# Kernel optimization log

Hardware: AMD Instinct MI355X
Metric: run time of the kernel (lower is better)

Reference implementation:

```python
import jax, jax.numpy as jnp
from jax import lax

D_MODEL = 1024
BATCH = 8
SEQ = 4096
DEPTH = 4

GRID_W = 64
CTX_LEN = 256
EPS = 1e-6

CHUNK = 128
A_GROUPS = 4
A_GROUP_DIM = 128
A_WIDTH = A_GROUPS * A_GROUP_DIM
HEAD_DIM = 64
B_Q_HEADS = 8
B_KV_HEADS = 2
B_GQA = B_Q_HEADS // B_KV_HEADS
B_WIDTH = B_Q_HEADS * HEAD_DIM
KV_WIDTH = B_KV_HEADS * HEAD_DIM
WINDOW = 128
BLOCK = 128
ROPE_THETA = 10000.0
AB_SIZES = (A_WIDTH, A_WIDTH, A_WIDTH, B_WIDTH, KV_WIDTH, KV_WIDTH, B_WIDTH)
AB_IN = 3 * A_WIDTH + 2 * B_WIDTH + 2 * KV_WIDTH
AB_MIX = A_WIDTH + B_WIDTH
AB_K_OFF = 3 * A_WIDTH + B_WIDTH

C_WIDTH = D_MODEL
C_HEADS = 4
C_BLOCK = C_WIDTH // C_HEADS
CONV_W = 4
CONV_LEFT = 2
LRU_C = 8.0

N_EVEN = (DEPTH + 1) // 2
N_ODD = DEPTH // 2


def _split(p, sizes):
    outs, off = [], 0
    for s in sizes:
        outs.append(p[..., off:off + s])
        off += s
    return outs


def rmsnorm(x, g):
    xf = x.astype(jnp.float32)
    y = xf * lax.rsqrt(jnp.mean(xf * xf, axis=-1, keepdims=True) + EPS)
    return (y * g).astype(x.dtype)


def group_layernorm(v, g, b):
    vf = v.astype(jnp.float32)
    mu = jnp.mean(vf, axis=-1, keepdims=True)
    var = jnp.mean(jnp.square(vf - mu), axis=-1, keepdims=True)
    return ((vf - mu) * lax.rsqrt(var + EPS) * g + b).astype(v.dtype)


def axial_rope(L):
    rows = L // GRID_W
    r, col = jnp.meshgrid(jnp.arange(rows), jnp.arange(GRID_W), indexing="ij")
    r = r.reshape(-1).astype(jnp.float32)
    col = col.reshape(-1).astype(jnp.float32)
    n_freq = HEAD_DIM // 4
    inv_freq = ROPE_THETA ** (-jnp.arange(n_freq, dtype=jnp.float32) / n_freq)
    ang = jnp.concatenate([r[:, None] * inv_freq, col[:, None] * inv_freq], axis=-1)
    return jnp.cos(ang), jnp.sin(ang)


def apply_rope(x, cos, sin):
    half = HEAD_DIM // 2
    x1, x2 = x[..., :half], x[..., half:]
    c, s = cos[None, :, None, :], sin[None, :, None, :]
    return jnp.concatenate([x1 * c - x2 * s, x2 * c + x1 * s], axis=-1).astype(x.dtype)


def chunk_gmlp(u, v, ln_g, ln_b, w_s, b_s):
    bsz, L, _ = u.shape
    n = L // CHUNK
    v = group_layernorm(v.reshape(bsz, L, A_GROUPS, A_GROUP_DIM),
                        ln_g.reshape(A_GROUPS, A_GROUP_DIM), ln_b.reshape(A_GROUPS, A_GROUP_DIM))
    v = v.reshape(bsz, n, CHUNK, A_GROUPS, A_GROUP_DIM)
    sv = jnp.einsum("gpq,bnqgd->bnpgd", w_s, v) + b_s.T[None, None, :, :, None]
    return u * sv.reshape(bsz, L, A_WIDTH)


def _sink_logits(sink, bsz, nq):
    s = sink.reshape(B_KV_HEADS, B_GQA).astype(jnp.float32)[None, :, :, None, None]
    return jnp.broadcast_to(s, (bsz, B_KV_HEADS, B_GQA, nq, 1))


def window_attention(q, k, v, k_c, v_c, sink):
    bsz, L, _, _ = q.shape
    Lc = k_c.shape[1]
    n = L // BLOCK
    q = q.reshape(bsz, L, B_KV_HEADS, B_GQA, HEAD_DIM) * (HEAD_DIM ** -0.5)
    pad = ((0, 0), (BLOCK, BLOCK), (0, 0), (0, 0))
    k_pad = jnp.pad(k, pad)
    v_pad = jnp.pad(v, pad)
    s_sink = _sink_logits(sink, bsz, BLOCK)

    def block(j):
        start = j * BLOCK
        qb = lax.dynamic_slice_in_dim(q, start, BLOCK, axis=1)
        kb = lax.dynamic_slice_in_dim(k_pad, start, 3 * BLOCK, axis=1)
        vb = lax.dynamic_slice_in_dim(v_pad, start, 3 * BLOCK, axis=1)
        s_loc = jnp.einsum("bqkgd,bskd->bkgqs", qb, kb).astype(jnp.float32)
        qpos = start + jnp.arange(BLOCK)
        kpos = start - BLOCK + jnp.arange(3 * BLOCK)
        valid = (jnp.abs(qpos[:, None] - kpos[None, :]) <= WINDOW) & (kpos[None, :] >= 0) & (kpos[None, :] < L)
        s_loc = jnp.where(valid, s_loc, -1e30)
        s_ctx = jnp.einsum("bqkgd,bskd->bkgqs", qb, k_c).astype(jnp.float32)
        p = jax.nn.softmax(jnp.concatenate([s_sink, s_ctx, s_loc], axis=-1), axis=-1)
        p_ctx = p[..., 1:1 + Lc].astype(v.dtype)
        p_loc = p[..., 1 + Lc:].astype(v.dtype)
        return (jnp.einsum("bkgqs,bskd->bqkgd", p_ctx, v_c)
                + jnp.einsum("bkgqs,bskd->bqkgd", p_loc, vb))

    out = lax.map(block, jnp.arange(n))
    return out.transpose(1, 0, 2, 3, 4, 5).reshape(bsz, L, B_WIDTH)


def context_attention(q_c, k_c, v_c, sink):
    bsz, Lc, _, _ = q_c.shape
    q_c = q_c.reshape(bsz, Lc, B_KV_HEADS, B_GQA, HEAD_DIM) * (HEAD_DIM ** -0.5)
    s = jnp.einsum("bqkgd,bskd->bkgqs", q_c, k_c).astype(jnp.float32)
    p = jax.nn.softmax(jnp.concatenate([_sink_logits(sink, bsz, Lc), s], axis=-1), axis=-1)
    out = jnp.einsum("bkgqs,bskd->bqkgd", p[..., 1:].astype(v_c.dtype), v_c)
    return out.reshape(bsz, Lc, B_WIDTH)


def even_mixer(h, hc, w_in, ln_g, ln_b, w_s, b_s, sink, w_out, cos, sin, need_ctx):
    bsz, L, _ = h.shape
    Lc = hc.shape[1]
    u, v, ga, q, k, vv, gb = _split(h @ w_in, AB_SIZES)
    ya = chunk_gmlp(jax.nn.gelu(u), jax.nn.gelu(v), ln_g, ln_b, w_s, b_s) * jax.nn.silu(ga)
    if need_ctx:
        uc, vc, gac, qc, kc, vvc, gbc = _split(hc @ w_in, AB_SIZES)
    else:
        kc, vvc = _split(hc @ w_in[:, AB_K_OFF:AB_K_OFF + 2 * KV_WIDTH], (KV_WIDTH, KV_WIDTH))
    kc = kc.reshape(bsz, Lc, B_KV_HEADS, HEAD_DIM)
    vvc = vvc.reshape(bsz, Lc, B_KV_HEADS, HEAD_DIM)
    q = apply_rope(q.reshape(bsz, L, B_Q_HEADS, HEAD_DIM), cos, sin)
    k = apply_rope(k.reshape(bsz, L, B_KV_HEADS, HEAD_DIM), cos, sin)
    vv = vv.reshape(bsz, L, B_KV_HEADS, HEAD_DIM)
    yb = window_attention(q, k, vv, kc, vvc, sink) * jax.nn.silu(gb)
    y = jnp.concatenate([ya, yb], axis=-1) @ w_out
    if not need_ctx:
        return y, None
    yac = chunk_gmlp(jax.nn.gelu(uc), jax.nn.gelu(vc), ln_g, ln_b, w_s, b_s) * jax.nn.silu(gac)
    ybc = context_attention(qc.reshape(bsz, Lc, B_Q_HEADS, HEAD_DIM), kc, vvc, sink) * jax.nn.silu(gbc)
    yc = jnp.concatenate([yac, ybc], axis=-1) @ w_out
    return y, yc


def depthwise_conv(z, w, b):
    ch = z.shape[-1]
    out = lax.conv_general_dilated(z, w[:, None, :], window_strides=(1,),
                                   padding=[(CONV_LEFT, CONV_W - 1 - CONV_LEFT)],
                                   dimension_numbers=("NWC", "WIO", "NWC"),
                                   feature_group_count=ch)
    return out + b


def rglru_coeffs(z, w_a, b_a, w_i, b_i, lam):
    bsz, L, _ = z.shape
    zb = z.reshape(bsz, L, C_HEADS, C_BLOCK)
    r = jax.nn.sigmoid((jnp.einsum("blhi,hij->blhj", zb, w_a).reshape(bsz, L, C_WIDTH) + b_a).astype(jnp.float32))
    ig = jax.nn.sigmoid((jnp.einsum("blhi,hij->blhj", zb, w_i).reshape(bsz, L, C_WIDTH) + b_i).astype(jnp.float32))
    log_a = -LRU_C * r * jax.nn.softplus(-lam.astype(jnp.float32))
    a = jnp.exp(log_a)
    bx = jnp.sqrt(-jnp.expm1(2.0 * log_a)) * (ig * z.astype(jnp.float32))
    return a, bx


def linear_scan(a, b, h0, reverse):
    if reverse:
        a, b = jnp.flip(a, axis=1), jnp.flip(b, axis=1)

    def combine(e1, e2):
        a1, b1 = e1
        a2, b2 = e2
        return a1 * a2, a2 * b1 + b2

    a_cum, b_cum = lax.associative_scan(combine, (a, b), axis=1)
    h = a_cum * h0[:, None, :] + b_cum
    if reverse:
        h = jnp.flip(h, axis=1)
    return h


def odd_mixer(h, hc, w_in, conv_w, conv_b, w_a, b_a, w_i, b_i, lam, w_out, need_ctx):
    bsz = h.shape[0]
    xr, g = _split(h @ w_in, (C_WIDTH, C_WIDTH))
    if need_ctx:
        xr_c, g_c = _split(hc @ w_in, (C_WIDTH, C_WIDTH))
    else:
        xr_c = hc @ w_in[:, :C_WIDTH]
    z = depthwise_conv(xr, conv_w, conv_b)
    z_c = depthwise_conv(xr_c, conv_w, conv_b)
    h_lat = None
    h_ctx = None
    for d, reverse in ((0, False), (1, True)):
        a_c, b_c = rglru_coeffs(z_c, w_a[d], b_a[d], w_i[d], b_i[d], lam[d])
        s_c = linear_scan(a_c, b_c, jnp.zeros((bsz, C_WIDTH), jnp.float32), reverse)
        h0 = s_c[:, 0] if reverse else s_c[:, -1]
        a_l, b_l = rglru_coeffs(z, w_a[d], b_a[d], w_i[d], b_i[d], lam[d])
        s_l = linear_scan(a_l, b_l, h0, reverse)
        h_lat = s_l if h_lat is None else h_lat + s_l
        if need_ctx:
            h_ctx = s_c if h_ctx is None else h_ctx + s_c
    y = (h_lat.astype(h.dtype) * jax.nn.silu(g)) @ w_out
    if not need_ctx:
        return y, None
    yc = (h_ctx.astype(hc.dtype) * jax.nn.silu(g_c)) @ w_out
    return y, yc


def setup_inputs(seed: int = 0) -> dict:
    key = jax.random.key(seed)
    ks = jax.random.split(key, 32)
    n = jax.random.normal
    f32 = jnp.float32
    d = D_MODEL
    u_lam = jax.random.uniform(ks[22], (N_ODD, 2, C_WIDTH), f32, minval=0.9, maxval=0.999)
    a0 = u_lam ** (1.0 / LRU_C)
    return {
        "x": n(ks[0], (BATCH, SEQ, d), f32),
        "c": n(ks[1], (BATCH, d), f32),
        "ctx": n(ks[2], (BATCH, CTX_LEN, d), f32),
        "c_ctx": n(ks[3], (d,), f32),
        "norm_g": 1.0 + 0.02 * n(ks[4], (DEPTH, d), f32),
        "w_mod": n(ks[5], (DEPTH, d, 3 * d), f32) * (0.5 * d ** -0.5),
        "b_mod": 0.02 * n(ks[6], (DEPTH, 3 * d), f32),
        "ab_w_in": n(ks[7], (N_EVEN, d, AB_IN), f32) * d ** -0.5,
        "a_ln_g": 1.0 + 0.02 * n(ks[8], (N_EVEN, A_WIDTH), f32),
        "a_ln_b": 0.02 * n(ks[9], (N_EVEN, A_WIDTH), f32),
        "a_w_s": n(ks[10], (N_EVEN, A_GROUPS, CHUNK, CHUNK), f32) * CHUNK ** -0.5,
        "a_b_s": 1.0 + 0.02 * n(ks[11], (N_EVEN, A_GROUPS, CHUNK), f32),
        "b_sink": 0.5 * n(ks[12], (N_EVEN, B_Q_HEADS), f32),
        "ab_w_out": n(ks[13], (N_EVEN, AB_MIX, d), f32) * AB_MIX ** -0.5,
        "c_w_in": n(ks[14], (N_ODD, d, 2 * C_WIDTH), f32) * d ** -0.5,
        "c_conv_w": n(ks[15], (N_ODD, CONV_W, C_WIDTH), f32) * CONV_W ** -0.5,
        "c_conv_b": 0.02 * n(ks[16], (N_ODD, C_WIDTH), f32),
        "c_w_a": n(ks[17], (N_ODD, 2, C_HEADS, C_BLOCK, C_BLOCK), f32) * C_BLOCK ** -0.5,
        "c_b_a": 0.02 * n(ks[18], (N_ODD, 2, C_WIDTH), f32),
        "c_w_i": n(ks[19], (N_ODD, 2, C_HEADS, C_BLOCK, C_BLOCK), f32) * C_BLOCK ** -0.5,
        "c_b_i": 0.02 * n(ks[20], (N_ODD, 2, C_WIDTH), f32),
        "c_lam": jnp.log(a0) - jnp.log1p(-a0),
        "c_w_out": n(ks[21], (N_ODD, C_WIDTH, d), f32) * C_WIDTH ** -0.5,
        "final_g": 1.0 + 0.02 * n(ks[23], (d,), f32),
    }


def reference(x, c, ctx, c_ctx, norm_g, w_mod, b_mod, ab_w_in, a_ln_g, a_ln_b, a_w_s, a_b_s, b_sink,
              ab_w_out, c_w_in, c_conv_w, c_conv_b, c_w_a, c_b_a, c_w_i, c_b_i, c_lam, c_w_out, final_g):
    L = x.shape[1]
    cos, sin = axial_rope(L)
    silu_c = jax.nn.silu(c)
    silu_cc = jax.nn.silu(c_ctx)
# ... rest of the reference not shown
```

## Files before the change

### kernel.hip

```cpp
#include <hip/hip_runtime.h>
#include <hip/hip_cooperative_groups.h>
#include <stdint.h>
#include <stdio.h>
namespace cg = cooperative_groups;

#ifndef COOP
#define COOP 1
#endif

typedef unsigned short bf16_t;
typedef __attribute__((ext_vector_type(8))) short bf16x8;
typedef __attribute__((ext_vector_type(16))) float f32x16;
typedef __attribute__((ext_vector_type(4))) unsigned int u32x4;
typedef __attribute__((ext_vector_type(2))) unsigned int u32x2;

constexpr int DM = 1024;
constexpr int NBATCH = 8;
constexpr int SEQL = 4096;
constexpr int LCTX = 256;
constexpr int NL = NBATCH * SEQL;
constexpr int NC = NBATCH * LCTX;
constexpr int NR = NL + NC;
constexpr int SMEM_BYTES = 72 * 1024;
constexpr int NTHREADS = 256;
// ... 182 lines not shown
      float h3 = v[i].w * rstd * g.w * (1.f + sc.w) + sh.w;
      u32x2 pk;
      pk.x = pack2(h0, h1);
      pk.y = pack2(h2, h3);
      *(u32x2*)(p.hbuf + (size_t)R * 1024 + k4 * 4) = pk;
      if (layer == 0) ((float4*)(p.xbuf + (size_t)R * 1024))[k4] = v[i];
    }
  }
}

__device__ void phase_final(const Params& p) {
  const int tid = otid();
  const int lane = tid & 63;
  const int gw = blockIdx.x * 4 + (tid >> 6);
  const int nw = gridDim.x * 4;
  for (int R = gw; R < NL; R += nw) {
    const float* src = p.xbuf + (size_t)R * 1024;
    float4 v[4];
#pragma unroll
    for (int i = 0; i < 4; ++i) v[i] = ((const float4*)src)[lane + 64 * i];
    float ss = 0.f;
#pragma unroll
    for (int i = 0; i < 4; ++i) ss += v[i].x * v[i].x + v[i].y * v[i].y + v[i].z * v[i].z + v[i].w * v[i].w;
    ss = wave_sum(ss);
    const float rstd = rsqrtf(ss * (1.f / 1024.f) + 1e-6f);
#pragma unroll
    for (int i = 0; i < 4; ++i) {
      const int k4 = lane + 64 * i;
      float4 g = ((const float4*)p.final_g)[k4];
      float4 o;
      o.x = v[i].x * rstd * g.x;
      o.y = v[i].y * rstd * g.y;
      o.z = v[i].z * rstd * g.z;
      o.w = v[i].w * rstd * g.w;
      ((float4*)(p.out + (size_t)R * 1024))[k4] = o;
    }
  }
}

constexpr int GS = 72;

__device__ __forceinline__ u32x4 add_bf16x8(u32x4 a, u32x4 b) {
  u32x4 r;
  r.x = pack2(lo_bf(a.x) + lo_bf(b.x), hi_bf(a.x) + hi_bf(b.x));
  r.y = pack2(lo_bf(a.y) + lo_bf(b.y), hi_bf(a.y) + hi_bf(b.y));
  r.z = pack2(lo_bf(a.z) + lo_bf(b.z), hi_bf(a.z) + hi_bf(b.z));
  r.w = pack2(lo_bf(a.w) + lo_bf(b.w), hi_bf(a.w) + hi_bf(b.w));
  return r;
}

template <int AMODE, class Epi>
__device__ void gemm_phase(const bf16_t* __restrict__ A0, const bf16_t* __restrict__ A1,
                           const bf16_t* __restrict__ Bt, int Mtiles, int Ntiles, char* smem, Epi epi) {
  bf16_t* As = (bf16_t*)smem;
  bf16_t* Bs = As + 128 * GS;
  const int tid = otid(), lane = tid & 63, w = tid >> 6;
  const int wm = w >> 1, wn = w & 1;
  const int r = lane & 31, h = lane >> 5;
  const int lrow = tid >> 3, kc = tid & 7;
  const int total = Mtiles * Ntiles;
  for (int tile = blockIdx.x; tile < total; tile += gridDim.x) {
    const int mt = tile / Ntiles, nt = tile % Ntiles;
    const int m0 = mt * 128, n0 = nt * 128;
    const size_t aoff = (size_t)(m0 + lrow) * 1024 + kc * 8;
    const bf16_t* bp = Bt + (size_t)(n0 + lrow) * 1024 + kc * 8;
    u32x4 ra[4], ra1[4], rb[4];
#pragma unroll
    for (int i = 0; i < 4; ++i) {
      ra[i] = *(const u32x4*)(A0 + aoff + (size_t)i * 32 * 1024);
      if (AMODE == 1) ra1[i] = *(const u32x4*)(A1 + aoff + (size_t)i * 32 * 1024);
      rb[i] = *(const u32x4*)(bp + (size_t)i * 32 * 1024);
    }
    f32x16 acc[2][2];
#pragma unroll
    for (int mi = 0; mi < 2; ++mi)
#pragma unroll
      for (int ni = 0; ni < 2; ++ni) acc[mi][ni] = zero16();
    for (int kt = 0; kt < 16; ++kt) {
      __syncthreads();
#pragma unroll
      for (int i = 0; i < 4; ++i) {
        u32x4 av = ra[i];
        if (AMODE == 1) av = add_bf16x8(av, ra1[i]);
        *(u32x4*)(As + (lrow + 32 * i) * GS + kc * 8) = av;
        *(u32x4*)(Bs + (lrow + 32 * i) * GS + kc * 8) = rb[i];
      }
      __syncthreads();
      if (kt < 15) {
        const int k0 = (kt + 1) * 64;
#pragma unroll
        for (int i = 0; i < 4; ++i) {
          ra[i] = *(const u32x4*)(A0 + aoff + (size_t)i * 32 * 1024 + k0);
          if (AMODE == 1) ra1[i] = *(const u32x4*)(A1 + aoff + (size_t)i * 32 * 1024 + k0);
          rb[i] = *(const u32x4*)(bp + (size_t)i * 32 * 1024 + k0);
        }
      }
      const bf16_t* Aw = As + (wm * 64 + r) * GS + h * 8;
      const bf16_t* Bw = Bs + (wn * 64 + r) * GS + h * 8;
#pragma unroll
      for (int ks = 0; ks < 4; ++ks) {
        bf16x8 a0 = *(const bf16x8*)(Aw + ks * 16);
        bf16x8 a1 = *(const bf16x8*)(Aw + 32 * GS + ks * 16);
        bf16x8 b0 = *(const bf16x8*)(Bw + ks * 16);
        bf16x8 b1 = *(const bf16x8*)(Bw + 32 * GS + ks * 16);
        acc[0][0] = __builtin_amdgcn_mfma_f32_32x32x16_bf16(a0, b0, acc[0][0], 0, 0, 0);
        acc[0][1] = __builtin_amdgcn_mfma_f32_32x32x16_bf16(a0, b1, acc[0][1], 0, 0, 0);
        acc[1][0] = __builtin_amdgcn_mfma_f32_32x32x16_bf16(a1, b0, acc[1][0], 0, 0, 0);
        acc[1][1] = __builtin_amdgcn_mfma_f32_32x32x16_bf16(a1, b1, acc[1][1], 0, 0, 0);
      }
    }
    epi(acc, m0 + wm * 64, n0 + wn * 64, lane);
  }
}


struct EpiEvenIn {
  EvenBufs e;
  __device__ void operator()(f32x16 (&acc)[2][2], int rb, int cb, int lane) const {
    const int r = lane & 31, h = lane >> 5;
    if (cb < 1536 || cb >= 2304) {
      bf16_t* dst;
      int c0;
      int mode;
      if (cb < 512) { dst = e.ug; c0 = cb; mode = 0; }
      else if (cb < 1024) { dst = e.vg; c0 = cb - 512; mode = 0; }
      else if (cb < 1536) { dst = e.gas; c0 = cb - 1024; mode = 1; }
      else { dst = e.gbs; c0 = cb - 2304; mode = 1; }
#pragma unroll
      for (int mi = 0; mi < 2; ++mi)
#pragma unroll
        for (int ni = 0; ni < 2; ++ni)
#pragma unroll
          for (int reg = 0; reg < 16; ++reg) {
            const int row = rb + mi * 32 + (reg & 3) + 8 * (reg >> 2) + 4 * h;
            const int col = c0 + ni * 32 + r;
            float v = acc[mi][ni][reg];
            v = (mode == 0) ? gelu_f(v) : silu_f(v);
            dst[(size_t)row * 512 + col] = f2bf(v);
          }
    } else if (cb < 2176) {
      const bool isq = cb < 2048;
      bf16_t* dst = isq ? e.qb : e.kb;
      const int c0 = isq ? (cb - 1536) : (cb - 2048);
      const int ld = isq ? 512 : 128;
      const float scale = isq ? 0.125f : 1.f;
      const bool latent = rb < NL;
      const float inv_freq = exp2f(-(float)(r & 15) * 0.8304820237218406f);
#pragma unroll
      for (int mi = 0; mi < 2; ++mi)
#pragma unroll
        for (int reg = 0; reg < 16; ++reg) {
          const int row = rb + mi * 32 + (reg & 3) + 8 * (reg >> 2) + 4 * h;
          float x1 = acc[mi][0][reg], x2 = acc[mi][1][reg];
          float o1 = x1, o2 = x2;
          if (latent) {
            const int t = row & (SEQL - 1);
            const float pos = (float)((r < 16) ? (t >> 6) : (t & 63));
            const float ang = pos * inv_freq;
            const float cs = __cosf(ang), sn = __sinf(ang);
            o1 = x1 * cs - x2 * sn;
            o2 = x2 * cs + x1 * sn;
          }
          dst[(size_t)row * ld + c0 + r] = f2bf(o1 * scale);
// ... 26 lines not shown
  }
};

struct EpiOddIn {
  OddBufs o;
  __device__ void operator()(f32x16 (&acc)[2][2], int rb, int cb, int lane) const {
    const int r = lane & 31, h = lane >> 5;
    const bool isg = cb >= 1024;
    bf16_t* dst = isg ? o.sg : o.xr;
    const int c0 = isg ? cb - 1024 : cb;
#pragma unroll
    for (int mi = 0; mi < 2; ++mi)
#pragma unroll
      for (int ni = 0; ni < 2; ++ni)
#pragma unroll
        for (int reg = 0; reg < 16; ++reg) {
          const int row = rb + mi * 32 + (reg & 3) + 8 * (reg >> 2) + 4 * h;
          const int col = c0 + ni * 32 + r;
          float v = acc[mi][ni][reg];
          if (isg) v = silu_f(v);
          dst[(size_t)row * 1024 + col] = f2bf(v);
        }
  }
};

struct EpiOut {
  float* xbuf;
  const float* mods_l;
  __device__ void operator()(f32x16 (&acc)[2][2], int rb, int cb, int lane) const {
    const int r = lane & 31, h = lane >> 5;
    const int bidx = (rb < NL) ? (rb >> 12) : 8;
    const float* gate = mods_l + (size_t)bidx * 3072 + 2048;
#pragma unroll
    for (int ni = 0; ni < 2; ++ni) {
      const int col = cb + ni * 32 + r;
      const float gv = gate[col];
#pragma unroll
      for (int mi = 0; mi < 2; ++mi)
#pragma unroll
        for (int reg = 0; reg < 16; ++reg) {
          const int row = rb + mi * 32 + (reg & 3) + 8 * (reg >> 2) + 4 * h;
          float* px = xbuf + (size_t)row * 1024 + col;
          *px = *px + gv * acc[mi][ni][reg];
        }
    }
  }
};

constexpr int AS = 72;

__device__ void attn_item(const Params& p, const EvenBufs& e, int item, char* smem, int ei) {
  bf16_t* Ks = (bf16_t*)smem;
  bf16_t* Vs = Ks + 64 * AS;
  const int tid = otid(), lane = tid & 63, w = tid >> 6;
  const int r = lane & 31, h = lane >> 5;
  int b, hq, start, R0;
  bool isctx;
  if (item < 2048) {
    b = item >> 8;
    hq = (item >> 5) & 7;
    const int qblk = item & 31;
    start = qblk * 128;
    R0 = b * SEQL + start;
    isctx = false;
  } else {
    const int it = item - 2048;
    b = it >> 4;
    hq = (it >> 1) & 7;
    start = (it & 1) * 128;
    R0 = NL + b * LCTX + start;
    isctx = true;
  }
  const int kvh = hq >> 2;
  const int qrow = R0 + w * 32 + r;
  bf16x8 qf[4];
#pragma unroll
  for (int s = 0; s < 4; ++s) qf[s] = *(const bf16x8*)(e.qb + (size_t)qrow * 512 + hq * 64 + s * 16 + h * 8);
  float m = p.b_sink[ei * 8 + hq], l = 1.f;
  f32x16 o[2];
  o[0] = zero16();
  o[1] = zero16();
  const int nblk = isctx ? 4 : 10;
  for (int kb = 0; kb < nblk; ++kb) {
    int krow0, kpos0 = 0, vstride;
    const bf16_t* vt;
    bool local = false;
    if (kb < 4) {
      krow0 = NL + b * LCTX + kb * 64;
      vt = e.vtc + (size_t)((b * 2 + kvh) * 64) * LCTX + kb * 64;
      vstride = LCTX;
    } else {
      kpos0 = start - 128 + (kb - 4) * 64;
      if (kpos0 < 0 || kpos0 >= SEQL) continue;
      krow0 = b * SEQL + kpos0;
      vt = e.vtl + (size_t)((b * 2 + kvh) * 64) * SEQL + kpos0;
      vstride = SEQL;
      local = true;
    }
    __syncthreads();
#pragma unroll
    for (int i = 0; i < 2; ++i) {
      const int c = tid + 256 * i;
      const int rr = c >> 3, cc = c & 7;
      *(u32x4*)(Ks + rr * AS + cc * 8) = *(const u32x4*)(e.kb + (size_t)(krow0 + rr) * 128 + kvh * 64 + cc * 8);
      *(u32x4*)(Vs + rr * AS + cc * 8) = *(const u32x4*)(vt + (size_t)rr * vstride + cc * 8);
    }
    __syncthreads();
// ... 28 lines not shown
    m = mx;
    float rs = 0.f;
#pragma unroll
    for (int kt = 0; kt < 2; ++kt)
#pragma unroll
      for (int reg = 0; reg < 16; ++reg) {
        const float pv = __expf(s[kt][reg] - mx);
        rs += pv;
        s[kt][reg] = pv;
      }
    rs += __shfl_xor(rs, 32);
    l = l * alpha + rs;
#pragma unroll
    for (int dt = 0; dt < 2; ++dt)
#pragma unroll
      for (int reg = 0; reg < 16; ++reg) o[dt][reg] *= alpha;
#pragma unroll
    for (int kt = 0; kt < 2; ++kt)
#pragma unroll
      for (int sp = 0; sp < 2; ++sp) {
        union { bf16x8 v; uint32_t u[4]; } pf;
#pragma unroll
        for (int j = 0; j < 4; ++j) pf.u[j] = pack2(s[kt][8 * sp + 2 * j], s[kt][8 * sp + 2 * j + 1]);
#pragma unroll
        for (int dt = 0; dt < 2; ++dt) {
          const bf16_t* vp = Vs + (dt * 32 + r) * AS + kt * 32 + sp * 16 + 4 * h;
          union { bf16x8 v; u32x2 u[2]; } af;
          af.u[0] = *(const u32x2*)(vp);
          af.u[1] = *(const u32x2*)(vp + 8);
          o[dt] = __builtin_amdgcn_mfma_f32_32x32x16_bf16(af.v, pf.v, o[dt], 0, 0, 0);
        }
      }
  }
  const float inv = 1.f / l;
  bf16_t* ymix = p.hbuf;
#pragma unroll
  for (int dt = 0; dt < 2; ++dt)
#pragma unroll
    for (int q4 = 0; q4 < 4; ++q4) {
      const int d0 = dt * 32 + 8 * q4 + 4 * h;
      const u32x2 g = *(const u32x2*)(e.gbs + (size_t)qrow * 512 + hq * 64 + d0);
      u32x2 pk;
      pk.x = pack2(o[dt][q4 * 4 + 0] * inv * lo_bf(g.x), o[dt][q4 * 4 + 1] * inv * hi_bf(g.x));
      pk.y = pack2(o[dt][q4 * 4 + 2] * inv * lo_bf(g.y), o[dt][q4 * 4 + 3] * inv * hi_bf(g.y));
      *(u32x2*)(ymix + (size_t)qrow * 1024 + 512 + hq * 64 + d0) = pk;
    }
}

constexpr int MS = 136;

__device__ void gmlp_item(const Params& p, const EvenBufs& e, int item, char* smem, int ei) {
  bf16_t* Ws = (bf16_t*)smem;
  bf16_t* VT = Ws + 128 * MS;
  const int tid = otid(), lane = tid & 63, w = tid >> 6;
  const int r = lane & 31, h = lane >> 5;
  const int wm = w >> 1, wn = w & 1;
  const int rt = item >> 2, g = item & 3;
  const int R0 = rt * 128;
  __syncthreads();
  {
    const float4* wsrc = (const float4*)(p.a_w_s + (size_t)(ei * 4 + g) * 128 * 128);
#pragma unroll
    for (int i = 0; i < 16; ++i) {
      const int idx = tid + 256 * i;
      const int pp = idx >> 5, q4 = idx & 31;
      float4 v = wsrc[idx];
      u32x2 pk;
      pk.x = pack2(v.x, v.y);
      pk.y = pack2(v.z, v.w);
      *(u32x2*)(Ws + pp * MS + q4 * 4) = pk;
    }
  }
#pragma unroll 1
  for (int hp = 0; hp < 2; ++hp) {
    const int q = hp * 64 + (tid >> 2), qt = tid & 3;
    const bf16_t* vsrc = e.vg + (size_t)(R0 + q) * 512 + g * 128 + qt * 32;
    float xv[32];
#pragma unroll
    for (int i = 0; i < 4; ++i) {
      u32x4 u = *(const u32x4*)(vsrc + i * 8);
      xv[i * 8 + 0] = lo_bf(u.x); xv[i * 8 + 1] = hi_bf(u.x);
      xv[i * 8 + 2] = lo_bf(u.y); xv[i * 8 + 3] = hi_bf(u.y);
      xv[i * 8 + 4] = lo_bf(u.z); xv[i * 8 + 5] = hi_bf(u.z);
      xv[i * 8 + 6] = lo_bf(u.w); xv[i * 8 + 7] = hi_bf(u.w);
    }
    float sm = 0.f;
#pragma unroll
    for (int j = 0; j < 32; ++j) sm += xv[j];
    sm += __shfl_xor(sm, 1);
    sm += __shfl_xor(sm, 2);
    const float mean = sm * (1.f / 128.f);
    float sq = 0.f;
#pragma unroll
    for (int j = 0; j < 32; ++j) { float dlt = xv[j] - mean; sq += dlt * dlt; }
    sq += __shfl_xor(sq, 1);
    sq += __shfl_xor(sq, 2);
    const float rstd = rsqrtf(sq * (1.f / 128.f) + 1e-6f);
    const float* lg = p.a_ln_g + ei * 512 + g * 128 + qt * 32;
    const float* lb = p.a_ln_b + ei * 512 + g * 128 + qt * 32;
#pragma unroll
    for (int j = 0; j < 32; ++j) {
      const float val = (xv[j] - mean) * rstd * lg[j] + lb[j];
      VT[(qt * 32 + j) * MS + q] = f2bf(val);
    }
  }
  __syncthreads();
  f32x16 acc[2][2];
// ... 57 lines not shown
    float cw[4][8], cbias[8];
#pragma unroll
    for (int j = 0; j < 4; ++j) {
      const float4 w0 = *(const float4*)(p.c_conv_w + ((size_t)oi * 4 + j) * 1024 + chb);
      const float4 w1 = *(const float4*)(p.c_conv_w + ((size_t)oi * 4 + j) * 1024 + chb + 4);
      cw[j][0] = w0.x; cw[j][1] = w0.y; cw[j][2] = w0.z; cw[j][3] = w0.w;
      cw[j][4] = w1.x; cw[j][5] = w1.y; cw[j][6] = w1.z; cw[j][7] = w1.w;
    }
    {
      const float4 b0 = *(const float4*)(p.c_conv_b + oi * 1024 + chb);
      const float4 b1 = *(const float4*)(p.c_conv_b + oi * 1024 + chb + 4);
      cbias[0] = b0.x; cbias[1] = b0.y; cbias[2] = b0.z; cbias[3] = b0.w;
      cbias[4] = b1.x; cbias[5] = b1.y; cbias[6] = b1.z; cbias[7] = b1.w;
    }
    float xw[11][8];
#pragma unroll
    for (int jj = 0; jj < 11; ++jj) {
      const int t = t0 - 2 + jj;
      u32x4 u = (u32x4){0u, 0u, 0u, 0u};
      if (t >= 0 && t < Ls) u = *(const u32x4*)(xr + (size_t)(R0 - 2 + jj) * 1024 + chb);
      xw[jj][0] = lo_bf(u.x); xw[jj][1] = hi_bf(u.x);
      xw[jj][2] = lo_bf(u.y); xw[jj][3] = hi_bf(u.y);
      xw[jj][4] = lo_bf(u.z); xw[jj][5] = hi_bf(u.z);
      xw[jj][6] = lo_bf(u.w); xw[jj][7] = hi_bf(u.w);
    }
#pragma unroll
    for (int i = 0; i < 8; ++i) {
      float z[8];
#pragma unroll
      for (int e2 = 0; e2 < 8; ++e2) {
        float a = cbias[e2];
#pragma unroll
        for (int j = 0; j < 4; ++j) a += cw[j][e2] * xw[i + j][e2];
        z[e2] = a;
      }
      u32x4 pk;
      pk.x = pack2(z[0], z[1]); pk.y = pack2(z[2], z[3]);
      pk.z = pack2(z[4], z[5]); pk.w = pack2(z[6], z[7]);
      *(u32x4*)(zb + (size_t)(R0 + i) * 1024 + chb) = pk;
    }
  }
}

constexpr int ZS = 264;

template <int DIR>
__device__ void rglru_item(const Params& p, const OddBufs& ob, int item, char* smem, int oi, bool need_ctx) {
  bf16_t* Zs = (bf16_t*)smem;
  float* segA = (float*)(Zs + 128 * ZS);
  float* segB = segA + 256;
  float* carry = segB + 256;
  float* La = (float*)Zs;
  float* Gz = La + 4096;
  const int tid = otid(), lane = tid & 63, w = tid >> 6;
  const int r = lane & 31, h = lane >> 5;
  const int wm = w >> 1, wn = w & 1;
  const int b = item >> 6, cs = item & 31;
  constexpr int dir = DIR;
  const int hd = cs >> 3, j0 = (cs & 7) * 32, c0 = cs * 32;
  bf16_t* sout = dir ? ob.sb : p.hbuf;
  const bf16_t* zb = ob.sg + (size_t)NR * 1024;
  __syncthreads();
  if (tid < 32) carry[tid] = 0.f;
  bf16x8 bfr[16];
  {
    const size_t mo = ((size_t)((oi * 2 + dir) * 4 + hd)) * 65536 + (size_t)(j0 + r) * 256 + h * 8;
    const bf16_t* wsrc = (wn ? p.wgi : p.wga) + mo;
#pragma unroll
    for (int ks = 0; ks < 16; ++ks) bfr[ks] = *(const bf16x8*)(wsrc + ks * 16);
  }
  const int gch = (oi * 2 + dir) * 1024 + c0 + r;
  const float gbias = wn ? p.c_b_i[gch] : p.c_b_a[gch];
  const float spl = log1pf(__expf(-p.c_lam[gch]));
  const int sc_c = tid & 31, sc_sg = tid >> 5;
  const int lrow = tid >> 5, kc = tid & 31;

  u32x4 zt[8];
  {
    const int Rs0 = NL + b * LCTX;
    const int ti0 = dir ? 1 : 0;
    const bf16_t* src = zb + (size_t)(Rs0 + ti0 * 128 + lrow) * 1024 + hd * 256 + kc * 8;
#pragma unroll
    for (int i = 0; i < 8; ++i) zt[i] = *(const u32x4*)(src + (size_t)i * 8 * 1024);
  }
  for (int step = 0; step < 34; ++step) {
    int Rs, ti;
    bool wr;
    if (step < 2) { Rs = NL + b * LCTX; ti = dir ? 1 - step : step; wr = need_ctx; }
    else { Rs = b * SEQL; ti = dir ? 31 - (step - 2) : (step - 2); wr = true; }
    const int t0 = ti * 128;
    __syncthreads();
    {
      const bf16_t* src2 = zb + (size_t)(Rs + t0 + lrow + 64) * 1024 + hd * 256 + kc * 8;
      u32x4 z2[8];
#pragma unroll
      for (int i = 0; i < 8; ++i) z2[i] = *(const u32x4*)(src2 + (size_t)i * 8 * 1024);
#pragma unroll
      for (int i = 0; i < 8; ++i) *(u32x4*)(Zs + (lrow + 8 * i) * ZS + kc * 8) = zt[i];
#pragma unroll
      for (int i = 0; i < 8; ++i) *(u32x4*)(Zs + (lrow + 64 + 8 * i) * ZS + kc * 8) = z2[i];
    }
    __syncthreads();
    if (step + 1 < 34) {
      const int ns = step + 1;
      int nRs, nti;
      if (ns < 2) { nRs = NL + b * LCTX; nti = dir ? 1 - ns : ns; }
      else { nRs = b * SEQL; nti = dir ? 31 - (ns - 2) : (ns - 2); }
      const bf16_t* src = zb + (size_t)(nRs + nti * 128 + lrow) * 1024 + hd * 256 + kc * 8;
#pragma unroll
      for (int i = 0; i < 8; ++i) zt[i] = *(const u32x4*)(src + (size_t)i * 8 * 1024);
    }
    f32x16 acc[2];
    acc[0] = zero16();
    acc[1] = zero16();
    {
      const bf16_t* Aw = Zs + (wm * 64 + r) * ZS + h * 8;
#pragma unroll
      for (int ks = 0; ks < 16; ++ks) {
        bf16x8 a0 = *(const bf16x8*)(Aw + ks * 16);
        bf16x8 a1 = *(const bf16x8*)(Aw + 32 * ZS + ks * 16);
        acc[0] = __builtin_amdgcn_mfma_f32_32x32x16_bf16(a0, bfr[ks], acc[0], 0, 0, 0);
        acc[1] = __builtin_amdgcn_mfma_f32_32x32x16_bf16(a1, bfr[ks], acc[1], 0, 0, 0);
      }
    }
#pragma unroll
    for (int mi = 0; mi < 2; ++mi)
#pragma unroll
      for (int reg = 0; reg < 16; ++reg) {
        const int row = wm * 64 + mi * 32 + (reg & 3) + 8 * (reg >> 2) + 4 * h;
        const float sgm = sigmoid_f(acc[mi][reg] + gbias);
        if (wn == 0) acc[mi][reg] = -8.f * sgm * spl;
        else acc[mi][reg] = sgm * bf2f(Zs[row * ZS + j0 + r]);
      }
    __syncthreads();
    {
      float* dstb = wn ? Gz : La;
#pragma unroll
      for (int mi = 0; mi < 2; ++mi)
#pragma unroll
        for (int reg = 0; reg < 16; ++reg) {
          const int row = wm * 64 + mi * 32 + (reg & 3) + 8 * (reg >> 2) + 4 * h;
          dstb[row * 32 + r] = acc[mi][reg];
        }
    }
    __syncthreads();
    const int sbase = DIR ? (7 - sc_sg) * 16 : sc_sg * 16;
    const unsigned voff = (unsigned)(sbase * 1024 + c0 + sc_c);
    const bf16_t* sgp = ob.sg + (size_t)(Rs + t0) * 1024;
    bf16_t* sop = sout + (size_t)(Rs + t0) * 1024;
    const float* Lap = La + sbase * 32 + sc_c;
    const float* Gzp = Gz + sbase * 32 + sc_c;
    bf16_t sgv[16];
    if (wr) {
#pragma unroll
      for (int i = 0; i < 16; ++i) sgv[i] = sgp[voff + (DIR ? 15 - i : i) * 1024];
    }
    {
      float A = 1.f, Bv = 0.f;
      float* Law = La + sbase * 32 + sc_c;
      float* Gzw = Gz + sbase * 32 + sc_c;
#pragma unroll
      for (int i = 0; i < 16; ++i) {
        const int ro = (DIR ? 15 - i : i) * 32;
        const float la = Lap[ro];
        const float a = __expf(la);
        const float mult = __builtin_amdgcn_sqrtf(fmaf(-a, a, 1.f));
        const float bx = mult * Gzp[ro];
        Law[ro] = a;
        Gzw[ro] = bx;
        Bv = a * Bv + bx;
        A *= a;
      }
      segA[sc_sg * 32 + sc_c] = A;
      segB[sc_sg * 32 + sc_c] = Bv;
    }
    __syncthreads();
    {
      float hh = carry[(step & 1) * 32 + sc_c];
      for (int s2 = 0; s2 < sc_sg; ++s2) hh = segA[s2 * 32 + sc_c] * hh + segB[s2 * 32 + sc_c];
#pragma unroll
      for (int i = 0; i < 16; ++i) {
        const int ro = (DIR ? 15 - i : i);
        hh = Lap[ro * 32] * hh + Gzp[ro * 32];
        if (wr) sop[voff + ro * 1024] = f2bf(hh * bf2f(sgv[i]));
      }
      if (sc_sg == 7) carry[((step + 1) & 1) * 32 + sc_c] = hh;
    }
  }
}

__device__ void phase_rglru(const Params& p, char* smem, int oi, bool need_ctx) {
  const OddBufs ob = odd_bufs(p);
  for (int item = blockIdx.x; item < 512; item += gridDim.x) {
    if ((item >> 5) & 1) rglru_item<1>(p, ob, item, smem, oi, need_ctx);
    else rglru_item<0>(p, ob, item, smem, oi, need_ctx);
  }
}

#define XB_TMO      128
#define XB_XCNT(j)  (256  + 64 * (j))
#define XB_XSUB(j)  (1280 + 64 * (j))
#define XB_XGEN(j)  (2304 + 64 * (j))
#define XB_TOP      3328
#define XB_TOPGEN   3392
#define XCD_BAR_WORDS 3456
#define XB_SPIN_CAP (1u << 18)
#define LAS __attribute__((address_space(3)))

__device__ __forceinline__ unsigned xb_ld(unsigned* p)              { return __hip_atomic_load(p, __ATOMIC_RELAXED, __HIP_MEMORY_SCOPE_AGENT); }
__device__ __forceinline__ unsigned xb_add(unsigned* p, unsigned v) { return __hip_atomic_fetch_add(p, v, __ATOMIC_RELAXED, __HIP_MEMORY_SCOPE_AGENT); }
__device__ __forceinline__ unsigned xb_xcc_id() { return (unsigned)__builtin_amdgcn_s_getreg((3 << 11) | 20) & 0xFu; }
#define XB_SPIN(cond, bar) do { unsigned _sp = 0; while (cond) { __builtin_amdgcn_s_sleep(1); \
    if ((++_sp & 255u) == 0u) { if (xb_ld(&(bar)[XB_TMO])) break; if (_sp > XB_SPIN_CAP) { atomicAdd(&(bar)[XB_TMO], 1u); break; } } } } while (0)

struct XcdBarrier {
    unsigned* bar; unsigned x;
    volatile LAS unsigned* st;
};

__device__ __forceinline__ XcdBarrier xcd_barrier_post(unsigned* bar, volatile LAS unsigned* st) {
    XcdBarrier b; b.bar = bar; b.x = xb_xcc_id(); b.st = st;
    if (threadIdx.x == 0) (void)xb_add(&bar[XB_XCNT(b.x)], 1u);
    return b;
}
__device__ __forceinline__ void xcd_barrier_complete(unsigned* bar, unsigned x, unsigned& nloc, unsigned& nx) {
    const unsigned G = gridDim.x * gridDim.y * gridDim.z;
    unsigned sum, cnt, mine, sp = 0u;
    for (;;) {
        sum = 0u; cnt = 0u; mine = 0u;
#pragma unroll
        for (unsigned j = 0; j < 16; ++j) { const unsigned c = xb_ld(&bar[XB_XCNT(j)]); sum += c; cnt += (c > 0u) ? 1u : 0u; mine = (j == x) ? c : mine; }
        if (sum == G) break;
        __builtin_amdgcn_s_sleep(1);
        if ((++sp & 255u) == 0u) { if (xb_ld(&bar[XB_TMO])) break; if (sp > XB_SPIN_CAP) { atomicAdd(&bar[XB_TMO], 1u); break; } }
    }
    nloc = mine > 0u ? mine : 1u; nx = cnt > 0u ? cnt : 1u;
}

__device__ __forceinline__ void xcd_barrier(const XcdBarrier& b) {
    asm volatile("s_waitcnt vmcnt(0)" ::: "memory");
    __syncthreads();
    if (threadIdx.x == 0) {
        unsigned* bar = b.bar;
        __builtin_amdgcn_s_waitcnt(0);
        unsigned nloc = b.st[0], nx = b.st[1];
        if (nloc == 0u) { xcd_barrier_complete(bar, b.x, nloc, nx); b.st[0] = nloc; b.st[1] = nx; }
// ... 33 lines not shown

constexpr int NPHASES = 20;

__device__ void run_phase(const Params& p0, int ph, char* smem) {
  if (ph == 0) { Params p; launder(p, p0); phase0(p, smem); return; }
  if (ph == 19) { Params p; launder(p, p0); phase_final(p); return; }
  int layer, sub;
  if (ph < 5) { layer = 0; sub = ph - 1; }
  else if (ph < 10) { layer = 1; sub = ph - 5; }
  else if (ph < 14) { layer = 2; sub = ph - 10; }
  else { layer = 3; sub = ph - 14; }
  const int idx = layer >> 1;
  const bool even = (layer & 1) == 0;
  const bool need_ctx = layer < 3;
  if (sub == 0) { Params p; launder(p, p0); phase_prep(p, layer); return; }
  if (even) {
    if (sub == 1) {
      Params p; launder(p, p0);
      EpiEvenIn epi; epi.e = even_bufs(p);
      gemm_phase<0>(p.hbuf, nullptr, p.wt_in_e + (size_t)idx * 2816 * 1024, NR / 128, 22, smem, epi);
    } else if (sub == 2) {
      Params p; launder(p, p0);
      phase_even_mix(p, smem, idx);
    } else {
      Params p; launder(p, p0);
      EpiOut epi; epi.xbuf = p.xbuf; epi.mods_l = p.mods + (size_t)layer * 9 * 3072;
      gemm_phase<0>(p.hbuf, nullptr, p.wt_out_e + (size_t)idx * 1024 * 1024, NR / 128, 8, smem, epi);
    }
  } else {
    if (sub == 1) {
      Params p; launder(p, p0);
      EpiOddIn epi; epi.o = odd_bufs(p);
      gemm_phase<0>(p.hbuf, nullptr, p.wt_in_o + (size_t)idx * 2048 * 1024, NR / 128, 16, smem, epi);
    } else if (sub == 2) {
      Params p; launder(p, p0);
      phase_conv(p, idx);
    } else if (sub == 3) {
      Params p; launder(p, p0);
      phase_rglru(p, smem, idx, need_ctx);
    } else {
      Params p; launder(p, p0);
      EpiOut epi; epi.xbuf = p.xbuf; epi.mods_l = p.mods + (size_t)layer * 9 * 3072;
      const OddBufs ob = odd_bufs(p);
      gemm_phase<1>(p.hbuf, ob.sb, p.wt_out_o + (size_t)idx * 1024 * 1024, (need_ctx ? NR : NL) / 128, 8, smem, epi);
    }
  }
}

__global__ void __launch_bounds__(NTHREADS, 2) mega_kernel(Params p, int ph_lo, int ph_hi, int use_bar) {
  __shared__ __attribute__((aligned(16))) char smem[SMEM_BYTES];
  __shared__ uint4 xb_words;
  if (threadIdx.x == 0) xb_words = make_uint4(0u, 0u, 0u, 0u);
  __syncthreads();
  XcdBarrier xb;
  if (use_bar == 1) xb = xcd_barrier_post(p.bar, (volatile LAS unsigned*)&xb_words);
  for (int ph = ph_lo; ph < ph_hi; ++ph) {
    run_phase(p, ph, smem);
    if (ph + 1 < ph_hi) {
      if (use_bar == 1) xcd_barrier(xb);
      else if (use_bar == 2) cg::this_grid().sync();
    }
  }
}

extern "C" void kernel_launch(void* const* d_in, const int* in_sizes, int n_in, void* d_out, int out_size,
                              void* d_ws, size_t ws_size, hipStream_t stream) {
  static int grid_blocks = 0;
  if (!grid_blocks) {
    int dev = 0, cus = 0, per_cu = 0;
    hipGetDevice(&dev);
    hipDeviceGetAttribute(&cus, hipDeviceAttributeMultiprocessorCount, dev);
    hipOccupancyMaxActiveBlocksPerMultiprocessor(&per_cu, mega_kernel, NTHREADS, 0);
    if (per_cu < 1) per_cu = 1;
    if (per_cu > 2) per_cu = 2;
    grid_blocks = cus * per_cu;
  }
  Params p{};
  const float** fp = (const float**)&p;
  for (int i = 0; i < 24; ++i) fp[i] = (const float*)d_in[i];
  p.out = (float*)d_out;
  char* ws = (char*)d_ws;
  size_t off = 0;
  auto take = [&](size_t bytes) { char* q = ws + off; off += (bytes + 255) & ~(size_t)255; return q; };
  p.xbuf = (float*)take((size_t)NR * 1024 * 4);
  p.mods = (float*)take((size_t)4 * 9 * 3072 * 4);
  p.hbuf = (bf16_t*)take((size_t)NR * 1024 * 2);
  p.ebuf = (bf16_t*)take((size_t)NR * 3072 * 2);
  p.wt_in_e = (bf16_t*)take((size_t)2 * 2816 * 1024 * 2);
  p.wt_out_e = (bf16_t*)take((size_t)2 * 1024 * 1024 * 2);
  p.wt_in_o = (bf16_t*)take((size_t)2 * 2048 * 1024 * 2);
  p.wt_out_o = (bf16_t*)take((size_t)2 * 1024 * 1024 * 2);
  p.wga = (bf16_t*)take((size_t)16 * 65536 * 2);
  p.wgi = (bf16_t*)take((size_t)16 * 65536 * 2);
  p.bar = (unsigned*)take((size_t)XCD_BAR_WORDS * 4);
  if (off > ws_size) fprintf(stderr, "workspace too small: need %zu have %zu\n", off, ws_size);
#if COOP
  hipMemsetAsync(p.bar, 0, (size_t)XCD_BAR_WORDS * 4, stream);
  int lo = 0, hi = NPHASES, ub = 1;
  void* args[] = {&p, &lo, &hi, &ub};
  hipError_t e = hipLaunchCooperativeKernel((void*)mega_kernel, dim3(grid_blocks), dim3(NTHREADS), args, 0, stream);
  if (e != hipSuccess) fprintf(stderr, "cooperative launch failed: %s (grid %d)\n", hipGetErrorString(e), grid_blocks);
#else
  for (int ph = 0; ph < NPHASES; ++ph) mega_kernel<<<grid_blocks, NTHREADS, 0, stream>>>(p, ph, ph + 1, 0);
#endif
}
```

Before: 3.761 ms.

## Double-buffer GEMM LDS, swizzle tiles per XCD, and restructure RG-LRU staging

The GEMM phase now uses two shared-memory buffers with deeper register prefetch, so only one barrier is needed per k-step, and it maps tiles so each XCD works on a contiguous band of M rows for L2 reuse. In the RG-LRU item, the next-chunk register prefetch is shrunk and moved after the MFMA stage, the segment-combine loop is unrolled with predication, and the gate-vector loads are hoisted earlier. RG-LRU items are remapped so items that share a batch land on the same XCD. Wave indices are made scalar through readfirstlane, and the barrier state is rebuilt at each phase instead of being held live across the loop. Together these aim to cut barrier stalls and L2 misses, at the cost of more LDS and registers in the GEMM, which could reduce occupancy below two blocks per CU.

```diff
diff --git a/kernel.hip b/kernel.hip
--- a/kernel.hip
+++ b/kernel.hip
@@ -258,63 +258,98 @@
 template <int AMODE, class Epi>
 __device__ void gemm_phase(const bf16_t* __restrict__ A0, const bf16_t* __restrict__ A1,
                            const bf16_t* __restrict__ Bt, int Mtiles, int Ntiles, char* smem, Epi epi) {
-  bf16_t* As = (bf16_t*)smem;
-  bf16_t* Bs = As + 128 * GS;
-  const int tid = otid(), lane = tid & 63, w = tid >> 6;
+  constexpr int PD = (AMODE == 1) ? 1 : 2;
+  constexpr int BUF = 2 * 128 * GS;
+  bf16_t* S0 = (bf16_t*)smem;
+  const int tid = otid(), lane = tid & 63, w = __builtin_amdgcn_readfirstlane(tid >> 6);
   const int wm = w >> 1, wn = w & 1;
   const int r = lane & 31, h = lane >> 5;
   const int lrow = tid >> 3, kc = tid & 7;
   const int total = Mtiles * Ntiles;
-  for (int tile = blockIdx.x; tile < total; tile += gridDim.x) {
-    const int mt = tile / Ntiles, nt = tile % Ntiles;
+  const int woff = lrow * GS + kc * 8;
+  const int aro = (wm * 64 + r) * GS + h * 8;
+  const int bro = 128 * GS + (wn * 64 + r) * GS + h * 8;
+  const bool swz = ((gridDim.x & 7) == 0) && ((Mtiles & 7) == 0);
+  const int xcd = blockIdx.x & 7;
+  const int Mx = Mtiles >> 3;
+  const int lstart = swz ? (int)(blockIdx.x >> 3) : (int)blockIdx.x;
+  const int lstep = swz ? (int)(gridDim.x >> 3) : (int)gridDim.x;
+  const int lend = swz ? Mx * Ntiles : total;
+  for (int L = lstart; L < lend; L += lstep) {
+    int mt, nt;
+    if (swz) {
+      const int gfull = 8 * Ntiles;
+      const int mg = L / gfull, rem = L - mg * gfull;
+      const int gs = min(8, Mx - mg * 8);
+      nt = rem / gs;
+      mt = xcd * Mx + mg * 8 + (rem - nt * gs);
+    } else {
+      mt = L / Ntiles;
+      nt = L - mt * Ntiles;
+    }
     const int m0 = mt * 128, n0 = nt * 128;
     const size_t aoff = (size_t)(m0 + lrow) * 1024 + kc * 8;
+    const bf16_t* ap = A0 + aoff;
+    const bf16_t* ap1 = (AMODE == 1) ? (A1 + aoff) : A0;
     const bf16_t* bp = Bt + (size_t)(n0 + lrow) * 1024 + kc * 8;
-    u32x4 ra[4], ra1[4], rb[4];
-#pragma unroll
-    for (int i = 0; i < 4; ++i) {
-      ra[i] = *(const u32x4*)(A0 + aoff + (size_t)i * 32 * 1024);
-      if (AMODE == 1) ra1[i] = *(const u32x4*)(A1 + aoff + (size_t)i * 32 * 1024);
-      rb[i] = *(const u32x4*)(bp + (size_t)i * 32 * 1024);
-    }
+    u32x4 ra[PD][4], ra1[PD][4], rb[PD][4];
+#define G_LOAD(S, KT)                                                                              \
+    {                                                                                              \
+      _Pragma("unroll") for (int i = 0; i < 4; ++i) {                                              \
+        ra[S][i] = *(const u32x4*)(ap + (size_t)i * 32 * 1024 + (KT) * 64);                        \
+        if (AMODE == 1) ra1[S][i] = *(const u32x4*)(ap1 + (size_t)i * 32 * 1024 + (KT) * 64);     \
+        rb[S][i] = *(const u32x4*)(bp + (size_t)i * 32 * 1024 + (KT) * 64);                        \
+      }                                                                                            \
+    }
+#define L_WRITE(S, BUFI)                                                                           \
+    {                                                                                              \
+      bf16_t* dstA = S0 + (BUFI) * BUF + woff;                                                     \
+      _Pragma("unroll") for (int i = 0; i < 4; ++i) {                                              \
+        u32x4 av = ra[S][i];                                                                       \
+        if (AMODE == 1) av = add_bf16x8(av, ra1[S][i]);                                            \
+        *(u32x4*)(dstA + 32 * i * GS) = av;                                                        \
+        *(u32x4*)(dstA + 128 * GS + 32 * i * GS) = rb[S][i];                                       \
+      }                                                                                            \
+    }
+    G_LOAD(0, 0);
+    L_WRITE(0, 0);
+#pragma unroll
+    for (int s = 0; s < PD; ++s) G_LOAD(s, 1 + s);
     f32x16 acc[2][2];
 #pragma unroll
     for (int mi = 0; mi < 2; ++mi)
 #pragma unroll
       for (int ni = 0; ni < 2; ++ni) acc[mi][ni] = zero16();
-    for (int kt = 0; kt < 16; ++kt) {
-      __syncthreads();
-#pragma unroll
-      for (int i = 0; i < 4; ++i) {
-        u32x4 av = ra[i];
-        if (AMODE == 1) av = add_bf16x8(av, ra1[i]);
-        *(u32x4*)(As + (lrow + 32 * i) * GS + kc * 8) = av;
-        *(u32x4*)(Bs + (lrow + 32 * i) * GS + kc * 8) = rb[i];
-      }
-      __syncthreads();
-      if (kt < 15) {
-        const int k0 = (kt + 1) * 64;
-#pragma unroll
-        for (int i = 0; i < 4; ++i) {
-          ra[i] = *(const u32x4*)(A0 + aoff + (size_t)i * 32 * 1024 + k0);
-          if (AMODE == 1) ra1[i] = *(const u32x4*)(A1 + aoff + (size_t)i * 32 * 1024 + k0);
-          rb[i] = *(const u32x4*)(bp + (size_t)i * 32 * 1024 + k0);
+#pragma unroll 1
+    for (int kt0 = 0; kt0 < 16; kt0 += 2) {
+#pragma unroll
+      for (int u = 0; u < 2; ++u) {
+        const int kt = kt0 + u;
+        constexpr int dummy = 0; (void)dummy;
+        const int s = (PD == 2) ? u : 0;
+        __syncthreads();
+        L_WRITE(s, (u ^ 1));
+        {
+          const int ktl = (kt + 1 + PD < 16) ? (kt + 1 + PD) : 15;
+          G_LOAD(s, ktl);
+        }
+        const bf16_t* Aw = S0 + u * BUF + aro;
+        const bf16_t* Bw = S0 + u * BUF + bro;
+#pragma unroll
+        for (int ks = 0; ks < 4; ++ks) {
+          bf16x8 a0 = *(const bf16x8*)(Aw + ks * 16);
+          bf16x8 a1 = *(const bf16x8*)(Aw + 32 * GS + ks * 16);
+          bf16x8 b0 = *(const bf16x8*)(Bw + ks * 16);
+          bf16x8 b1 = *(const bf16x8*)(Bw + 32 * GS + ks * 16);
+          acc[0][0] = __builtin_amdgcn_mfma_f32_32x32x16_bf16(a0, b0, acc[0][0], 0, 0, 0);
+          acc[0][1] = __builtin_amdgcn_mfma_f32_32x32x16_bf16(a0, b1, acc[0][1], 0, 0, 0);
+          acc[1][0] = __builtin_amdgcn_mfma_f32_32x32x16_bf16(a1, b0, acc[1][0], 0, 0, 0);
+          acc[1][1] = __builtin_amdgcn_mfma_f32_32x32x16_bf16(a1, b1, acc[1][1], 0, 0, 0);
         }
       }
-      const bf16_t* Aw = As + (wm * 64 + r) * GS + h * 8;
-      const bf16_t* Bw = Bs + (wn * 64 + r) * GS + h * 8;
-#pragma unroll
-      for (int ks = 0; ks < 4; ++ks) {
-        bf16x8 a0 = *(const bf16x8*)(Aw + ks * 16);
-        bf16x8 a1 = *(const bf16x8*)(Aw + 32 * GS + ks * 16);
-        bf16x8 b0 = *(const bf16x8*)(Bw + ks * 16);
-        bf16x8 b1 = *(const bf16x8*)(Bw + 32 * GS + ks * 16);
-        acc[0][0] = __builtin_amdgcn_mfma_f32_32x32x16_bf16(a0, b0, acc[0][0], 0, 0, 0);
-        acc[0][1] = __builtin_amdgcn_mfma_f32_32x32x16_bf16(a0, b1, acc[0][1], 0, 0, 0);
-        acc[1][0] = __builtin_amdgcn_mfma_f32_32x32x16_bf16(a1, b0, acc[1][0], 0, 0, 0);
-        acc[1][1] = __builtin_amdgcn_mfma_f32_32x32x16_bf16(a1, b1, acc[1][1], 0, 0, 0);
-      }
-    }
+    }
+#undef G_LOAD
+#undef L_WRITE
     epi(acc, m0 + wm * 64, n0 + wn * 64, lane);
   }
 }
@@ -447,7 +482,7 @@
 __device__ void attn_item(const Params& p, const EvenBufs& e, int item, char* smem, int ei) {
   bf16_t* Ks = (bf16_t*)smem;
   bf16_t* Vs = Ks + 64 * AS;
-  const int tid = otid(), lane = tid & 63, w = tid >> 6;
+  const int tid = otid(), lane = tid & 63, w = __builtin_amdgcn_readfirstlane(tid >> 6);
   const int r = lane & 31, h = lane >> 5;
   int b, hq, start, R0;
   bool isctx;
@@ -582,7 +617,7 @@
 __device__ void gmlp_item(const Params& p, const EvenBufs& e, int item, char* smem, int ei) {
   bf16_t* Ws = (bf16_t*)smem;
   bf16_t* VT = Ws + 128 * MS;
-  const int tid = otid(), lane = tid & 63, w = tid >> 6;
+  const int tid = otid(), lane = tid & 63, w = __builtin_amdgcn_readfirstlane(tid >> 6);
   const int r = lane & 31, h = lane >> 5;
   const int wm = w >> 1, wn = w & 1;
   const int rt = item >> 2, g = item & 3;
@@ -746,7 +781,7 @@
   float* carry = segB + 256;
   float* La = (float*)Zs;
   float* Gz = La + 4096;
-  const int tid = otid(), lane = tid & 63, w = tid >> 6;
+  const int tid = otid(), lane = tid & 63, w = __builtin_amdgcn_readfirstlane(tid >> 6);
   const int r = lane & 31, h = lane >> 5;
   const int wm = w >> 1, wn = w & 1;
   const int b = item >> 6, cs = item & 31;
@@ -769,14 +804,16 @@
   const int sc_c = tid & 31, sc_sg = tid >> 5;
   const int lrow = tid >> 5, kc = tid & 31;
 
-  u32x4 zt[8];
+  u32x4 zt[4];
   {
     const int Rs0 = NL + b * LCTX;
     const int ti0 = dir ? 1 : 0;
     const bf16_t* src = zb + (size_t)(Rs0 + ti0 * 128 + lrow) * 1024 + hd * 256 + kc * 8;
 #pragma unroll
-    for (int i = 0; i < 8; ++i) zt[i] = *(const u32x4*)(src + (size_t)i * 8 * 1024);
-  }
+    for (int i = 0; i < 4; ++i) zt[i] = *(const u32x4*)(src + (size_t)i * 8 * 1024);
+  }
+  const int sbase = DIR ? (7 - sc_sg) * 16 : sc_sg * 16;
+  const unsigned voff = (unsigned)(sbase * 1024 + c0 + sc_c);
   for (int step = 0; step < 34; ++step) {
     int Rs, ti;
     bool wr;
@@ -785,14 +822,64 @@
     const int t0 = ti * 128;
     __syncthreads();
     {
-      const bf16_t* src2 = zb + (size_t)(Rs + t0 + lrow + 64) * 1024 + hd * 256 + kc * 8;
-      u32x4 z2[8];
-#pragma unroll
-      for (int i = 0; i < 8; ++i) z2[i] = *(const u32x4*)(src2 + (size_t)i * 8 * 1024);
-#pragma unroll
-      for (int i = 0; i < 8; ++i) *(u32x4*)(Zs + (lrow + 8 * i) * ZS + kc * 8) = zt[i];
-#pragma unroll
-      for (int i = 0; i < 8; ++i) *(u32x4*)(Zs + (lrow + 64 + 8 * i) * ZS + kc * 8) = z2[i];
+      const bf16_t* src2 = zb + (size_t)(Rs + t0 + lrow + 32) * 1024 + hd * 256 + kc * 8;
+      u32x4 z2[12];
+#pragma unroll
+      for (int i = 0; i < 12; ++i) z2[i] = *(const u32x4*)(src2 + (size_t)i * 8 * 1024);
+#pragma unroll
+      for (int i = 0; i < 4; ++i) *(u32x4*)(Zs + (lrow + 8 * i) * ZS + kc * 8) = zt[i];
+#pragma unroll
+      for (int i = 0; i < 12; ++i) *(u32x4*)(Zs + (lrow + 32 + 8 * i) * ZS + kc * 8) = z2[i];
+    }
+    const bf16_t* sgp = ob.sg + (size_t)(Rs + t0) * 1024;
+    bf16_t sgv[16];
+    if (wr) {
+#pragma unroll
+      for (int i = 0; i < 16; ++i) sgv[i] = sgp[voff + (DIR ? 15 - i : i) * 1024];
+    }
+    __syncthreads();
+    f32x16 acc[2];
+    acc[0] = zero16();
+    acc[1] = zero16();
+    {
+      const bf16_t* Aw = Zs + (wm * 64 + r) * ZS + h * 8;
+#pragma unroll
+      for (int ks = 0; ks < 16; ++ks) {
+        bf16x8 a0 = *(const bf16x8*)(Aw + ks * 16);
+        bf16x8 a1 = *(const bf16x8*)(Aw + 32 * ZS + ks * 16);
+        acc[0] = __builtin_amdgcn_mfma_f32_32x32x16_bf16(a0, bfr[ks], acc[0], 0, 0, 0);
+        acc[1] = __builtin_amdgcn_mfma_f32_32x32x16_bf16(a1, bfr[ks], acc[1], 0, 0, 0);
+      }
+    }
+    if (wn == 0) {
+#pragma unroll
+      for (int mi = 0; mi < 2; ++mi)
+#pragma unroll
+        for (int reg = 0; reg < 16; ++reg) acc[mi][reg] = -8.f * spl * sigmoid_f(acc[mi][reg] + gbias);
+    } else {
+#pragma unroll
+      for (int mi = 0; mi < 2; ++mi) {
+        float zv[16];
+#pragma unroll
+        for (int reg = 0; reg < 16; ++reg) {
+          const int row = wm * 64 + mi * 32 + (reg & 3) + 8 * (reg >> 2) + 4 * h;
+          zv[reg] = bf2f(Zs[row * ZS + j0 + r]);
+        }
+#pragma unroll
+        for (int reg = 0; reg < 16; ++reg) acc[mi][reg] = zv[reg] * sigmoid_f(acc[mi][reg] + gbias);
+        asm volatile("" ::: "memory");
+      }
+    }
+    __syncthreads();
+    {
+      float* dstb = wn ? Gz : La;
+#pragma unroll
+      for (int mi = 0; mi < 2; ++mi)
+#pragma unroll
+        for (int reg = 0; reg < 16; ++reg) {
+          const int row = wm * 64 + mi * 32 + (reg & 3) + 8 * (reg >> 2) + 4 * h;
+          dstb[row * 32 + r] = acc[mi][reg];
+        }
     }
     __syncthreads();
     if (step + 1 < 34) {
@@ -802,53 +889,11 @@
       else { nRs = b * SEQL; nti = dir ? 31 - (ns - 2) : (ns - 2); }
       const bf16_t* src = zb + (size_t)(nRs + nti * 128 + lrow) * 1024 + hd * 256 + kc * 8;
 #pragma unroll
-      for (int i = 0; i < 8; ++i) zt[i] = *(const u32x4*)(src + (size_t)i * 8 * 1024);
-    }
-    f32x16 acc[2];
-    acc[0] = zero16();
-    acc[1] = zero16();
-    {
-      const bf16_t* Aw = Zs + (wm * 64 + r) * ZS + h * 8;
-#pragma unroll
-      for (int ks = 0; ks < 16; ++ks) {
-        bf16x8 a0 = *(const bf16x8*)(Aw + ks * 16);
-        bf16x8 a1 = *(const bf16x8*)(Aw + 32 * ZS + ks * 16);
-        acc[0] = __builtin_amdgcn_mfma_f32_32x32x16_bf16(a0, bfr[ks], acc[0], 0, 0, 0);
-        acc[1] = __builtin_amdgcn_mfma_f32_32x32x16_bf16(a1, bfr[ks], acc[1], 0, 0, 0);
-      }
-    }
-#pragma unroll
-    for (int mi = 0; mi < 2; ++mi)
-#pragma unroll
-      for (int reg = 0; reg < 16; ++reg) {
-        const int row = wm * 64 + mi * 32 + (reg & 3) + 8 * (reg >> 2) + 4 * h;
-        const float sgm = sigmoid_f(acc[mi][reg] + gbias);
-        if (wn == 0) acc[mi][reg] = -8.f * sgm * spl;
-        else acc[mi][reg] = sgm * bf2f(Zs[row * ZS + j0 + r]);
-      }
-    __syncthreads();
-    {
-      float* dstb = wn ? Gz : La;
-#pragma unroll
-      for (int mi = 0; mi < 2; ++mi)
-#pragma unroll
-        for (int reg = 0; reg < 16; ++reg) {
-          const int row = wm * 64 + mi * 32 + (reg & 3) + 8 * (reg >> 2) + 4 * h;
-          dstb[row * 32 + r] = acc[mi][reg];
-        }
-    }
-    __syncthreads();
-    const int sbase = DIR ? (7 - sc_sg) * 16 : sc_sg * 16;
-    const unsigned voff = (unsigned)(sbase * 1024 + c0 + sc_c);
-    const bf16_t* sgp = ob.sg + (size_t)(Rs + t0) * 1024;
+      for (int i = 0; i < 4; ++i) zt[i] = *(const u32x4*)(src + (size_t)i * 8 * 1024);
+    }
     bf16_t* sop = sout + (size_t)(Rs + t0) * 1024;
     const float* Lap = La + sbase * 32 + sc_c;
     const float* Gzp = Gz + sbase * 32 + sc_c;
-    bf16_t sgv[16];
-    if (wr) {
-#pragma unroll
-      for (int i = 0; i < 16; ++i) sgv[i] = sgp[voff + (DIR ? 15 - i : i) * 1024];
-    }
     {
       float A = 1.f, Bv = 0.f;
       float* Law = La + sbase * 32 + sc_c;
@@ -871,7 +916,13 @@
     __syncthreads();
     {
       float hh = carry[(step & 1) * 32 + sc_c];
-      for (int s2 = 0; s2 < sc_sg; ++s2) hh = segA[s2 * 32 + sc_c] * hh + segB[s2 * 32 + sc_c];
+      {
+        float sa[7], sbv[7];
+#pragma unroll
+        for (int s2 = 0; s2 < 7; ++s2) { sa[s2] = segA[s2 * 32 + sc_c]; sbv[s2] = segB[s2 * 32 + sc_c]; }
+#pragma unroll
+        for (int s2 = 0; s2 < 7; ++s2) hh = (s2 < sc_sg) ? (sa[s2] * hh + sbv[s2]) : hh;
+      }
 #pragma unroll
       for (int i = 0; i < 16; ++i) {
         const int ro = (DIR ? 15 - i : i);
@@ -885,7 +936,10 @@
 
 __device__ void phase_rglru(const Params& p, char* smem, int oi, bool need_ctx) {
   const OddBufs ob = odd_bufs(p);
-  for (int item = blockIdx.x; item < 512; item += gridDim.x) {
+  for (int it0 = blockIdx.x; it0 < 512; it0 += gridDim.x) {
+    const int xcd = it0 & 7, slot = it0 >> 3;
+    const int grp = xcd * 4 + (slot >> 4), j = slot & 15;
+    const int item = ((grp >> 2) << 6) | ((j >> 3) << 5) | ((grp & 3) << 3) | (j & 7);
     if ((item >> 5) & 1) rglru_item<1>(p, ob, item, smem, oi, need_ctx);
     else rglru_item<0>(p, ob, item, smem, oi, need_ctx);
   }
@@ -1025,13 +1079,15 @@
   __shared__ uint4 xb_words;
   if (threadIdx.x == 0) xb_words = make_uint4(0u, 0u, 0u, 0u);
   __syncthreads();
-  XcdBarrier xb;
-  if (use_bar == 1) xb = xcd_barrier_post(p.bar, (volatile LAS unsigned*)&xb_words);
+  if (use_bar == 1) (void)xcd_barrier_post(p.bar, (volatile LAS unsigned*)&xb_words);
   for (int ph = ph_lo; ph < ph_hi; ++ph) {
     run_phase(p, ph, smem);
     if (ph + 1 < ph_hi) {
-      if (use_bar == 1) xcd_barrier(xb);
-      else if (use_bar == 2) cg::this_grid().sync();
+      if (use_bar == 1) {
+        XcdBarrier xb;
+        xb.bar = p.bar; xb.x = xb_xcc_id(); xb.st = (volatile LAS unsigned*)&xb_words;
+        xcd_barrier(xb);
+      } else if (use_bar == 2) cg::this_grid().sync();
     }
   }
 }
```

New measurement: 3.604 ms. 4.2% less time.
